# Performance work log

Hardware: AMD Instinct MI355X
Metric: run time of the kernel (lower is better)

## Reference

```python
"""Hybrid decoder trunk (2 layers) with Hymba-style parallel head groups.

Each layer: RMSNorm -> ONE combined input projection whose columns are partitioned
among three causal token mixers running in parallel on the same normalised input:
  A) multi-head latent attention (low-rank compressed q and kv, decoupled rotary key),
  B) differential attention (two softmax maps per head, difference weights the values,
     learned lambda, per-head RMSNorm scaled by (1 - lambda_init)),
  C) sliding-window (128) grouped-query attention with learned per-head sinks, in banded
     128-position blocks.
Head-group outputs are concatenated and passed through ONE output projection, added to the
residual; then RMSNorm -> dense SwiGLU FFN -> residual. A single T5 relative-position bias
table (32 causal log buckets x heads of B and C) is shared by both layers. 16 learned meta
tokens are prepended (positions 0..15) in a leading 128-slot block (slots 16..127 are
masked padding), so real tokens start exactly on a block boundary; they are dropped at the end.

Inputs: x (BATCH, SEQ, D_MODEL) float32 plus parameters (see setup_inputs).
Output: (BATCH, SEQ, D_MODEL).
"""
import math
import jax, jax.numpy as jnp
from jax import lax

D_MODEL = 1024
BATCH = 4
SEQ = 8192
DEPTH = 2

N_META = 16
BLK = 128
META_BLK = BLK

MLA_HEADS = 6
MLA_Q_RANK = 256
MLA_KV_RANK = 128
MLA_NOPE = 64
MLA_ROPE = 32
MLA_V = 64
ROPE_THETA = 10000.0

DIFF_HEADS = 4
DIFF_QK = 32
DIFF_V = 2 * DIFF_QK

SWA_HEADS = 6
SWA_KV_HEADS = 2
SWA_HD = 64
WINDOW = 128

REL_BUCKETS = 32
REL_MAX_DIST = 128
N_BIAS_HEADS = DIFF_HEADS + SWA_HEADS

D_FF = -(-(8 * D_MODEL) // (3 * 256)) * 256
NEG_INF = -1e30

IN_WIDTHS = (MLA_Q_RANK, MLA_KV_RANK, MLA_ROPE,
             DIFF_HEADS * 2 * DIFF_QK, DIFF_HEADS * 2 * DIFF_QK, DIFF_HEADS * DIFF_V,
             SWA_HEADS * SWA_HD, SWA_KV_HEADS * SWA_HD, SWA_KV_HEADS * SWA_HD)
D_IN = sum(IN_WIDTHS)
IN_OFFSETS = tuple(sum(IN_WIDTHS[:i + 1]) for i in range(len(IN_WIDTHS) - 1))
D_MIX = MLA_HEADS * MLA_V + DIFF_HEADS * DIFF_V + SWA_HEADS * SWA_HD


def rms_norm(x, g, eps=1e-6):
    xf = x.astype(jnp.float32)
    y = xf * lax.rsqrt(jnp.mean(xf * xf, axis=-1, keepdims=True) + eps)
    return (y * g.astype(jnp.float32)).astype(x.dtype)


def rotate(x, cos, sin):
    x1, x2 = jnp.split(x, 2, axis=-1)
    return jnp.concatenate([x1 * cos - x2 * sin, x2 * cos + x1 * sin], axis=-1)


def t5_bucket(q_pos, k_pos):
    """Causal T5 bucket of distance n = q_pos - k_pos >= 0."""
    n = jnp.maximum(q_pos - k_pos, 0)
    max_exact = REL_BUCKETS // 2
    nf = jnp.maximum(n, max_exact).astype(jnp.float32)
    large = max_exact + (jnp.log(nf / max_exact) / math.log(REL_MAX_DIST / max_exact)
                         * (REL_BUCKETS - max_exact)).astype(jnp.int32)
    large = jnp.minimum(large, REL_BUCKETS - 1)
    return jnp.where(n < max_exact, n, large)


def masked_softmax(logits, mask):
    z = jnp.where(mask, logits.astype(jnp.float32), NEG_INF)
    return jax.nn.softmax(z, axis=-1)


def mla_mixer(c_q, c_kv, k_rope, q_norm, w_qb, kv_norm, w_kvb, cos, sin, idx, valid):
    B, L, _ = c_q.shape
    q = (rms_norm(c_q, q_norm) @ w_qb).reshape(B, L, MLA_HEADS, MLA_NOPE + MLA_ROPE)
    q_nope = q[..., :MLA_NOPE]
    q_rot = rotate(q[..., MLA_NOPE:], cos[None, :, None], sin[None, :, None])
    kv = (rms_norm(c_kv, kv_norm) @ w_kvb).reshape(B, L, MLA_HEADS, MLA_NOPE + MLA_V)
    k_nope, v = kv[..., :MLA_NOPE], kv[..., MLA_NOPE:]
    k_rot = rotate(k_rope, cos[None], sin[None])
    scale = (MLA_NOPE + MLA_ROPE) ** -0.5

    def one_block(i):
        s = i * BLK
        qn = lax.dynamic_slice_in_dim(q_nope, s, BLK, axis=1)
        qr = lax.dynamic_slice_in_dim(q_rot, s, BLK, axis=1)
        logits = (jnp.einsum('bqhd,bkhd->bhqk', qn, k_nope)
                  + jnp.einsum('bqhd,bkd->bhqk', qr, k_rot)) * scale
        q_idx = s + jnp.arange(BLK)
        mask = (idx[None, :] <= q_idx[:, None]) & valid[None, :]
        p = masked_softmax(logits, mask).astype(v.dtype)
        return jnp.einsum('bhqk,bkhd->bqhd', p, v)

    out = lax.map(one_block, jnp.arange(L // BLK))
    return out.transpose(1, 0, 2, 3, 4).reshape(B, L, MLA_HEADS * MLA_V)


def diff_mixer(q, k, v, lam_p, sub_g, lam_init, bias_tab, pos, idx, valid):
    B, L, _ = q.shape
    q = q.reshape(B, L, DIFF_HEADS, 2, DIFF_QK)
    k = k.reshape(B, L, DIFF_HEADS, 2, DIFF_QK)
    v = v.reshape(B, L, DIFF_HEADS, DIFF_V)
    lp = lam_p.astype(jnp.float32)
    lam = jnp.exp(jnp.sum(lp[0] * lp[1])) - jnp.exp(jnp.sum(lp[2] * lp[3])) + lam_init
    scale = DIFF_QK ** -0.5

    def one_block(i):
        s = i * BLK
        qb = lax.dynamic_slice_in_dim(q, s, BLK, axis=1)
        q_idx = s + jnp.arange(BLK)
        q_pos = lax.dynamic_slice_in_dim(pos, s, BLK)
        bias = bias_tab[t5_bucket(q_pos[:, None], pos[None, :])]
        bias = bias.transpose(2, 0, 1).astype(jnp.float32)
        logits = jnp.einsum('bqhcd,bkhcd->bchqk', qb, k).astype(jnp.float32) * scale + bias[None, None]
        mask = (idx[None, :] <= q_idx[:, None]) & valid[None, :]
        p = masked_softmax(logits, mask)
        attn = (p[:, 0] - lam * p[:, 1]).astype(v.dtype)
        return jnp.einsum('bhqk,bkhd->bqhd', attn, v)

    out = lax.map(one_block, jnp.arange(L // BLK))
    out = out.transpose(1, 0, 2, 3, 4).reshape(B, L, DIFF_HEADS, DIFF_V)
    out = rms_norm(out, sub_g) * (1.0 - lam_init)
    return out.reshape(B, L, DIFF_HEADS * DIFF_V)


def swa_mixer(q, k, v, sinks, bias_tab, pos, real):
    B, L, _ = q.shape
    nb = L // BLK
    G, R = SWA_KV_HEADS, SWA_HEADS // SWA_KV_HEADS
    qb = q.reshape(B, nb, BLK, G, R, SWA_HD)
    kb = k.reshape(B, nb, BLK, G, SWA_HD)
    vb = v.reshape(B, nb, BLK, G, SWA_HD)

    def band(t, meta):
        prev = jnp.concatenate([t[:, :1], t[:, :-1]], axis=1)
        meta_b = jnp.broadcast_to(meta[:, None], (B, nb) + meta.shape[1:])
        return jnp.concatenate([meta_b, prev, t], axis=2)

    keys = band(kb, k.reshape(B, L, G, SWA_HD)[:, :N_META])
    vals = band(vb, v.reshape(B, L, G, SWA_HD)[:, :N_META])
    K = N_META + 2 * BLK
    blk = jnp.arange(nb)
    ar = jnp.arange(BLK)
    q_idx = blk[:, None] * BLK + ar[None, :]
    prev_idx = jnp.maximum(blk - 1, 0)[:, None] * BLK + ar[None, :]
    k_idx = jnp.concatenate([jnp.broadcast_to(jnp.arange(N_META), (nb, N_META)), prev_idx, q_idx], axis=1)
    in_band = jnp.arange(K) >= N_META
    q_pos, k_pos = pos[q_idx], pos[k_idx]
    causal = k_idx[:, None, :] <= q_idx[:, :, None]
    window_ok = (q_pos[:, :, None] - k_pos[:, None, :]) < WINDOW
    mask = causal & jnp.where(in_band[None, None, :], real[k_idx][:, None, :] & window_ok, True)
    bias = bias_tab[t5_bucket(q_pos[:, :, None], k_pos[:, None, :])]
    bias = bias.transpose(0, 3, 1, 2).reshape(nb, G, R, BLK, K).astype(jnp.float32)
    logits = jnp.einsum('bnqgrd,bnkgd->bngrqk', qb, keys).astype(jnp.float32) * (SWA_HD ** -0.5) + bias[None]
    logits = jnp.where(mask[None, :, None, None], logits, NEG_INF)
    sink = sinks.astype(jnp.float32).reshape(G, R)[None, None, :, :, None, None]
    m = jnp.maximum(jnp.max(logits, axis=-1, keepdims=True), sink)
    p = jnp.exp(logits - m)
    p = p / (jnp.sum(p, axis=-1, keepdims=True) + jnp.exp(sink - m))
    out = jnp.einsum('bngrqk,bnkgd->bnqgrd', p.astype(v.dtype), vals)
    return out.reshape(B, L, SWA_HEADS * SWA_HD)


def setup_inputs(seed: int = 0) -> dict:
    key = jax.random.key(seed)
    ks = jax.random.split(key, 20)
    n = jax.random.normal
    f32 = jnp.float32
    return {
        "x": n(ks[0], (BATCH, SEQ, D_MODEL), f32),
        "meta_tokens": n(ks[1], (N_META, D_MODEL), f32),
        "rel_bias": 0.5 * n(ks[2], (REL_BUCKETS, N_BIAS_HEADS), f32),
        "attn_norm": 1.0 + 0.02 * n(ks[3], (DEPTH, D_MODEL), f32),
        "w_in": n(ks[4], (DEPTH, D_MODEL, D_IN), f32) * D_MODEL ** -0.5,
        "mla_q_norm": 1.0 + 0.02 * n(ks[5], (DEPTH, MLA_Q_RANK), f32),
        "mla_w_qb": n(ks[6], (DEPTH, MLA_Q_RANK, MLA_HEADS * (MLA_NOPE + MLA_ROPE)), f32) * MLA_Q_RANK ** -0.5,
        "mla_kv_norm": 1.0 + 0.02 * n(ks[7], (DEPTH, MLA_KV_RANK), f32),
        "mla_w_kvb": n(ks[8], (DEPTH, MLA_KV_RANK, MLA_HEADS * (MLA_NOPE + MLA_V)), f32) * MLA_KV_RANK ** -0.5,
        "diff_lambda": 0.1 * n(ks[9], (DEPTH, 4, DIFF_QK), f32),
        "diff_subln": 1.0 + 0.02 * n(ks[10], (DEPTH, DIFF_V), f32),
        "swa_sinks": n(ks[11], (DEPTH, SWA_HEADS), f32),
        "w_out": n(ks[12], (DEPTH, D_MIX, D_MODEL), f32) * D_MIX ** -0.5,
        "ffn_norm": 1.0 + 0.02 * n(ks[13], (DEPTH, D_MODEL), f32),
        "w_gate": n(ks[14], (DEPTH, D_MODEL, D_FF), f32) * D_MODEL ** -0.5,
        "w_up": n(ks[15], (DEPTH, D_MODEL, D_FF), f32) * D_MODEL ** -0.5,
        "w_down": n(ks[16], (DEPTH, D_FF, D_MODEL), f32) * D_FF ** -0.5,
        "final_norm": 1.0 + 0.02 * n(ks[17], (D_MODEL,), f32),
    }


def reference(x, meta_tokens, rel_bias, attn_norm, w_in, mla_q_norm, mla_w_qb, mla_kv_norm, mla_w_kvb,
              diff_lambda, diff_subln, swa_sinks, w_out, ffn_norm, w_gate, w_up, w_down, final_norm):
    B = x.shape[0]
    meta = jnp.broadcast_to(meta_tokens.astype(x.dtype)[None], (B, N_META, D_MODEL))
    pad = jnp.zeros((B, META_BLK - N_META, D_MODEL), x.dtype)
    h = jnp.concatenate([meta, pad, x], axis=1)
    L = h.shape[1]
    idx = jnp.arange(L)
    real = idx >= META_BLK
    valid = real | (idx < N_META)
    pos = jnp.where(real, idx - META_BLK + N_META, jnp.minimum(idx, N_META - 1))
    inv_freq = ROPE_THETA ** (-jnp.arange(0, MLA_ROPE, 2, dtype=jnp.float32) / MLA_ROPE)
    ang = pos.astype(jnp.float32)[:, None] * inv_freq[None, :]
    cos, sin = jnp.cos(ang).astype(x.dtype), jnp.sin(ang).astype(x.dtype)
    bias_b, bias_c = rel_bias[:, :DIFF_HEADS], rel_bias[:, DIFF_HEADS:]

    for l in range(DEPTH):
        hn = rms_norm(h, attn_norm[l])
        proj = hn @ w_in[l]
        c_q, c_kv, k_rope, dq, dk, dv, sq, sk, sv = jnp.split(proj, IN_OFFSETS, axis=-1)
        y_a = mla_mixer(c_q, c_kv, k_rope, mla_q_norm[l], mla_w_qb[l], mla_kv_norm[l], mla_w_kvb[l],
                        cos, sin, idx, valid)
        lam_init = 0.8 - 0.6 * math.exp(-0.3 * l)
        y_b = diff_mixer(dq, dk, dv, diff_lambda[l], diff_subln[l], lam_init, bias_b, pos, idx, valid)
        y_c = swa_mixer(sq, sk, sv, swa_sinks[l], bias_c, pos, real)
        h = h + jnp.concatenate([y_a, y_b, y_c], axis=-1) @ w_out[l]
        hn = rms_norm(h, ffn_norm[l])
        h = h + (jax.nn.silu(hn @ w_gate[l]) * (hn @ w_up[l])) @ w_down[l]

    h = rms_norm(h, final_norm)
    return h[:, META_BLK:]
```

## Files before the change

### kernel.hip

```cpp
#include <hip/hip_runtime.h>
#include <hip/hip_cooperative_groups.h>
#include <cstdio>
#include <cstdint>
namespace cg = cooperative_groups;

typedef unsigned short bf16_t;
typedef short bf16x8 __attribute__((ext_vector_type(8)));
typedef float f32x4 __attribute__((ext_vector_type(4)));
typedef float f32x16 __attribute__((ext_vector_type(16)));
typedef unsigned u32x2 __attribute__((ext_vector_type(2)));
typedef unsigned u32x4 __attribute__((ext_vector_type(4)));
#define LAS __attribute__((address_space(3)))
typedef LAS unsigned char* ldsp_t;

constexpr int DM = 1024, SEQ = 8192, E = 8256  , NREAL = 32768, ROWS = 33024  ;
constexpr int DFF = 2816, N_IN = 2048, N_GU = 5632;
constexpr float LOG2E = 1.4426950408889634f;
constexpr float QSC_A = 0.10206207261596575f * LOG2E;
constexpr float QSC_D = 0.17677669529663687f * LOG2E;
constexpr float QSC_S = 0.125f * LOG2E;
constexpr float NEG = -1e30f;

constexpr size_t WS_CTL = 0;
constexpr size_t WS_ROPE = 4096;
// ... 375 lines not shown
#pragma unroll
      for (int rr = 0; rr < 16; ++rr) {
        const float a = bf2f(wv[rr].x & 0xffff), b = bf2f(wv[rr].x >> 16), c = bf2f(wv[rr].y & 0xffff), d = bf2f(wv[rr].y >> 16);
        const float ss = wave_sum(a * a + b * b + c * c + d * d);
        if (lane == 0) rsb[wid * 32 + r0 + rr] = rsqrtf(ss * (isq ? 1.0f / 256.0f : 1.0f / 128.0f) + 1e-6f);
      }
    }
    epi.brow = brow;
    if (isq) gemm_tile(cqkv, 512, wqb, 256, 256, brow, pn * BM, epi);
    else {
      ShiftEpi<EpiUp> sh2{&epi, 768};
      gemm_tile(cqkv + 256, 512, wkvb, 256, 256, brow, (pn - 3) * BM, sh2);
    }
  }
}

__device__ __forceinline__ void norm_phase(const float* H, const float* g, bf16_t* HN) {
  const int lane = ltid() & 63, gw = blockIdx.x * 8 + (ltid() >> 6), nw = gridDim.x * 8;
  f32x4 gv[4];
#pragma unroll
  for (int i = 0; i < 4; ++i) gv[i] = *(const f32x4*)(g + lane * 4 + 256 * i);
  for (int row = gw; row < NREAL + 64; row += 2 * nw) {
    const int row2 = row + nw < NREAL + 64 ? row + nw : row;
    const float* p = H + (size_t)row * DM + lane * 4; const float* p2 = H + (size_t)row2 * DM + lane * 4; f32x4 v[4], u[4]; float ss = 0.f, ss2 = 0.f;
#pragma unroll
    for (int i = 0; i < 4; ++i) { v[i] = *(const f32x4*)(p + 256 * i); u[i] = *(const f32x4*)(p2 + 256 * i); }
#pragma unroll
    for (int i = 0; i < 4; ++i) { ss += v[i][0] * v[i][0] + v[i][1] * v[i][1] + v[i][2] * v[i][2] + v[i][3] * v[i][3]; ss2 += u[i][0] * u[i][0] + u[i][1] * u[i][1] + u[i][2] * u[i][2] + u[i][3] * u[i][3]; }
    ss = wave_sum(ss); ss2 = wave_sum(ss2); const float rs = rsqrtf(ss * (1.0f / 1024.0f) + 1e-6f), rs2 = rsqrtf(ss2 * (1.0f / 1024.0f) + 1e-6f);
    bf16_t* q = HN + (size_t)row * DM + lane * 4; bf16_t* q2 = HN + (size_t)row2 * DM + lane * 4;
#pragma unroll
    for (int i = 0; i < 4; ++i) { store4bf(q + 256 * i, v[i] * rs * gv[i]); store4bf(q2 + 256 * i, u[i] * rs2 * gv[i]); }
  }
}
__device__ __forceinline__ void init_phase(const float* x, const float* meta, const float* g, float* H, bf16_t* HN) {
  const int lane = ltid() & 63, gw = blockIdx.x * 8 + (ltid() >> 6), nw = gridDim.x * 8;
  f32x4 gv[4];
#pragma unroll
  for (int i = 0; i < 4; ++i) gv[i] = *(const f32x4*)(g + lane * 4 + 256 * i);
  for (int row = gw; row < ROWS; row += nw) {
    const float* p = row < NREAL ? x + (size_t)row * DM : meta + (size_t)((row - NREAL) & 15) * DM; const bool live = row < NREAL + 64;
    p += lane * 4; f32x4 v[4]; float ss = 0.f;
#pragma unroll
    for (int i = 0; i < 4; ++i) { v[i] = live ? *(const f32x4*)(p + 256 * i) : (f32x4){0.f, 0.f, 0.f, 0.f}; ss += v[i][0] * v[i][0] + v[i][1] * v[i][1] + v[i][2] * v[i][2] + v[i][3] * v[i][3]; }
    ss = wave_sum(ss); const float rs = rsqrtf(ss * (1.0f / 1024.0f) + 1e-6f);
    float* hq = H + (size_t)row * DM + lane * 4; bf16_t* q = HN + (size_t)row * DM + lane * 4;
#pragma unroll
    for (int i = 0; i < 4; ++i) { *(f32x4*)(hq + 256 * i) = v[i]; store4bf(q + 256 * i, v[i] * rs * gv[i]); }
  }
}
__device__ __forceinline__ void final_phase(const float* H, const float* g, float* out) {
  const int lane = ltid() & 63, gw = blockIdx.x * 8 + (ltid() >> 6), nw = gridDim.x * 8;
  f32x4 gv[4];
#pragma unroll
  for (int i = 0; i < 4; ++i) gv[i] = *(const f32x4*)(g + lane * 4 + 256 * i);
  for (int row = gw; row < NREAL; row += 2 * nw) {
    const int row2 = row + nw < NREAL ? row + nw : row;
    const float* p = H + (size_t)row * DM + lane * 4; const float* p2 = H + (size_t)row2 * DM + lane * 4; f32x4 v[4], u[4]; float ss = 0.f, ss2 = 0.f;
#pragma unroll
    for (int i = 0; i < 4; ++i) { v[i] = *(const f32x4*)(p + 256 * i); u[i] = *(const f32x4*)(p2 + 256 * i); }
#pragma unroll
    for (int i = 0; i < 4; ++i) { ss += v[i][0] * v[i][0] + v[i][1] * v[i][1] + v[i][2] * v[i][2] + v[i][3] * v[i][3]; ss2 += u[i][0] * u[i][0] + u[i][1] * u[i][1] + u[i][2] * u[i][2] + u[i][3] * u[i][3]; }
    ss = wave_sum(ss); ss2 = wave_sum(ss2); const float rs = rsqrtf(ss * (1.0f / 1024.0f) + 1e-6f), rs2 = rsqrtf(ss2 * (1.0f / 1024.0f) + 1e-6f);
    float* q = out + (size_t)row * DM + lane * 4; float* q2 = out + (size_t)row2 * DM + lane * 4;
#pragma unroll
    for (int i = 0; i < 4; ++i) { *(f32x4*)(q + 256 * i) = v[i] * rs * gv[i]; *(f32x4*)(q2 + 256 * i) = u[i] * rs2 * gv[i]; }
  }
}

__device__ __forceinline__ int rowmap(int id, int n) { return id == 0 ? n : id == 1 ? (n < 416 ? n : n + 96) : id == 2 ? ((n >> 7) * 256 + (n & 127)) : ((n >> 7) * 256 + 128 + (n & 127)); }
__device__ __forceinline__ void wt_job(const float* __restrict__ W, int K, int N, bf16_t* __restrict__ Wt, int ldo, int mapid, const float* __restrict__ gain, int rot) {
  LAS float* tile = (LAS float*)lds_raw;
  const int tid = ltid(), ntk = K / 64, ntn = N / 32, tot = ntk * ntn;
  const int vb = (blockIdx.x + rot) % gridDim.x;
  const int n4 = tid & 7, k = tid >> 3;
  for (int t0 = vb * 4; t0 < tot; t0 += gridDim.x * 4) {
    f32x4 v[4];
#pragma unroll
    for (int j = 0; j < 4; ++j) { const int t = t0 + j; if (t < tot) { const int k0 = (t % ntk) * 64, n0 = (t / ntk) * 32;
        v[j] = *(const f32x4*)(W + (size_t)(k0 + k) * N + n0 + n4 * 4); if (gain) v[j] *= gain[k0 + k]; } }
#pragma unroll
    for (int j = 0; j < 4; ++j) if (t0 + j < tot) {
#pragma unroll
      for (int q = 0; q < 4; ++q) tile[j * 2080 + (n4 * 4 + q) * 65 + k] = v[j][q]; }
    __syncthreads();
#pragma unroll
    for (int h2 = 0; h2 < 2; ++h2) { const int j = (tid >> 8) + 2 * h2, t = t0 + j;
      if (t < tot) { const int k0 = (t % ntk) * 64, n0 = (t / ntk) * 32, n = (tid & 255) >> 3, kc = tid & 7; LAS const float* s = tile + j * 2080 + n * 65 + kc * 8; u32x4 w;
        w.x = cvt_pk_bf16(s[0], s[1]); w.y = cvt_pk_bf16(s[2], s[3]); w.z = cvt_pk_bf16(s[4], s[5]); w.w = cvt_pk_bf16(s[6], s[7]);
        *(u32x4*)(Wt + (size_t)rowmap(mapid, n0 + n) * ldo + k0 + kc * 8) = w; } }
    __syncthreads();
  }
}
__device__ __forceinline__ void zero_rows(bf16_t* p, int rows, int rowelems, int ld) {
  const int cpr = rowelems / 8, tot = rows * cpr;
  for (int i = blockIdx.x * 512 + ltid(); i < tot; i += gridDim.x * 512) { const int r = i / cpr, c = i % cpr; *(u32x4*)(p + (size_t)r * ld + c * 8) = (u32x4){0u, 0u, 0u, 0u}; }
}

__device__ __forceinline__ void prologue(const Params& P) {
  unsigned char* ws = P.ws; const int tid = ltid();
  if (blockIdx.x == 0 && tid < 64) {
    unsigned* ctl = (unsigned*)(ws + WS_CTL);
    if (tid < 8 || (tid >= 16 && tid < 48)) ctl[tid] = 0u;
#pragma unroll
    for (int l = 0; l < 2; ++l) {
      const float* lp = P.dlam + l * 128; float v = tid < 32 ? lp[tid] * lp[32 + tid] : lp[64 + tid - 32] * lp[96 + tid - 32];
      v += shx<16>(v); v += shx<8>(v); v += shx<4>(v); v += shx<2>(v); v += shx<1>(v);
      const float s01 = __builtin_bit_cast(float, __builtin_amdgcn_readlane(__builtin_bit_cast(int, v), 0)), s23 = __builtin_bit_cast(float, __builtin_amdgcn_readlane(__builtin_bit_cast(int, v), 32)); const float li = l == 0 ? 0.2f : 0.35550906f;
      if (tid == 0) ((float*)ctl)[8 + l] = __expf(s01) - __expf(s23) + li;
    }
  }
  { float2* rope = (float2*)(ws + WS_ROPE);
    for (int i = blockIdx.x * 512 + tid; i < 8208 * 16; i += gridDim.x * 512) { const float ang = (float)(i >> 4) * INVF[i & 15]; float s, c; sincosf(ang, &s, &c); rope[i] = make_float2(c, s); } }
  for (int l = 0; l < 2; ++l) {
    bf16_t* win = (bf16_t*)(ws + WS_WIN) + (size_t)l * N_IN * 1024; bf16_t* wqb = (bf16_t*)(ws + WS_WQB) + (size_t)l * 768 * 256; bf16_t* wkvb = (bf16_t*)(ws + WS_WKVB) + (size_t)l * 768 * 256;
    wt_job(P.w_in + (size_t)l * 1024 * 1824, 1024, 1824, win, 1024, 1, nullptr, 0);
    wt_job(P.w_gate + (size_t)l * 1024 * DFF, 1024, DFF, (bf16_t*)(ws + WS_WGU) + (size_t)l * N_GU * 1024, 1024, 2, nullptr, 144);
    wt_job(P.w_up + (size_t)l * 1024 * DFF, 1024, DFF, (bf16_t*)(ws + WS_WGU) + (size_t)l * N_GU * 1024, 1024, 3, nullptr, 16);
    wt_job(P.w_down + (size_t)l * DFF * 1024, DFF, 1024, (bf16_t*)(ws + WS_WDN) + (size_t)l * 1024 * DFF, DFF, 0, nullptr, 144);
    wt_job(P.w_out + (size_t)l * 1024 * 1024, 1024, 1024, (bf16_t*)(ws + WS_WOUT) + (size_t)l * 1024 * 1024, 1024, 0, nullptr, 16);
    wt_job(P.w_qb + (size_t)l * 256 * 576, 256, 576, wqb, 256, 0, P.q_norm + l * 256, 16);
    wt_job(P.w_kvb + (size_t)l * 128 * 768, 128, 768, wkvb, 256, 0, P.kv_norm + l * 128, 88);
    zero_rows(win + 416 * 1024, 96, 1024, 1024); zero_rows(win + 1920 * 1024, 128, 1024, 1024);
    zero_rows(wqb + 576 * 256, 192, 256, 256); zero_rows(wkvb + 128, 768, 128, 256);
  }
  zero_rows((bf16_t*)(ws + WS_KA) + 16 * 96, 24, 48 * 96, E * 96); zero_rows((bf16_t*)(ws + WS_VTA) + 16, 24 * 64, 48, E);
  zero_rows((bf16_t*)(ws + WS_KD) + 16 * 64, 16, 48 * 64, E * 64); zero_rows((bf16_t*)(ws + WS_VTD) + 16, 16 * 64, 48, E);
  zero_rows((bf16_t*)(ws + WS_KS) + 16 * 64, 8, 48 * 64, E * 64); zero_rows((bf16_t*)(ws + WS_VTS) + 16, 8 * 64, 48, E);
  init_phase(P.x, P.meta, P.attn_norm, (float*)(ws + WS_H), (bf16_t*)(ws + WS_HN));
}

struct SM { float m, l; f32x16 o0, o1; };

__device__ __forceinline__ float max3f(float a, float b, float c) { return __builtin_fmaxf(__builtin_fmaxf(a, b), c); }

constexpr float DEFER_THR = 8.0f;
__device__ __forceinline__ void softmax_tile(f32x16& s0, f32x16& s1, SM& st, float boff, ldsp_t vb, int hh, int r) {
  bf16x8 va0[2][2], va1[2][2];
#pragma unroll
  for (int kb = 0; kb < 2; ++kb)
#pragma unroll
    for (int s2 = 0; s2 < 2; ++s2) {
      va0[kb][s2] = *(LAS const bf16x8*)(vb + r * 144 + (kb * 32 + s2 * 16 + hh * 8) * 2);
      va1[kb][s2] = *(LAS const bf16x8*)(vb + (32 + r) * 144 + (kb * 32 + s2 * 16 + hh * 8) * 2);
    }
  float zmax = max3f(s0[0], s0[1], s0[2]);
#pragma unroll
  for (int k = 0; k < 6; ++k) zmax = max3f(zmax, s0[3 + 2 * k], s0[4 + 2 * k]);
  zmax = max3f(zmax, s0[15], s1[0]);
#pragma unroll
  for (int k = 0; k < 7; ++k) zmax = max3f(zmax, s1[1 + 2 * k], s1[2 + 2 * k]);
  zmax = fmaxf(zmax, s1[15]);
#pragma unroll
  for (int i = 0; i < 16; ++i) { s0[i] = __builtin_amdgcn_exp2f(s0[i]); s1[i] = __builtin_amdgcn_exp2f(s1[i]); }
  if (__any((zmax + boff > st.m + DEFER_THR) || (st.m != boff))) {
    const float zt = max32(zmax) + boff; const bool need = zt > st.m + DEFER_THR;
    const float mn = need ? zt : st.m, alpha = __builtin_amdgcn_exp2f(st.m - mn), f = __builtin_amdgcn_exp2f(__builtin_fminf(boff - mn, 120.f)); st.m = mn;
#pragma unroll
    for (int i = 0; i < 16; ++i) { s0[i] *= f; s1[i] *= f; st.o0[i] *= alpha; st.o1[i] *= alpha; }
    st.l *= alpha;
  }
  float ls = 0.f;
#pragma unroll
  for (int i = 0; i < 16; ++i) ls += s0[i] + s1[i];
  st.l += ls;
  bf16x8 pf[2][2];
#pragma unroll
  for (int s2 = 0; s2 < 2; ++s2) {
    u32x4 w0, w1;
    w0.x = cvt_pk_bf16(s0[8 * s2 + 0], s0[8 * s2 + 1]); w0.y = cvt_pk_bf16(s0[8 * s2 + 2], s0[8 * s2 + 3]); w0.z = cvt_pk_bf16(s0[8 * s2 + 4], s0[8 * s2 + 5]); w0.w = cvt_pk_bf16(s0[8 * s2 + 6], s0[8 * s2 + 7]);
    w1.x = cvt_pk_bf16(s1[8 * s2 + 0], s1[8 * s2 + 1]); w1.y = cvt_pk_bf16(s1[8 * s2 + 2], s1[8 * s2 + 3]); w1.z = cvt_pk_bf16(s1[8 * s2 + 4], s1[8 * s2 + 5]); w1.w = cvt_pk_bf16(s1[8 * s2 + 6], s1[8 * s2 + 7]);
    pf[0][s2] = __builtin_bit_cast(bf16x8, w0); pf[1][s2] = __builtin_bit_cast(bf16x8, w1);
  }
#pragma unroll
  for (int kb = 0; kb < 2; ++kb)
#pragma unroll
    for (int s2 = 0; s2 < 2; ++s2) {
      st.o0 = __builtin_amdgcn_mfma_f32_32x32x16_bf16(va0[kb][s2], pf[kb][s2], st.o0, 0, 0, 0);
      st.o1 = __builtin_amdgcn_mfma_f32_32x32x16_bf16(va1[kb][s2], pf[kb][s2], st.o1, 0, 0, 0);
    }
}

template <int MODE, bool lookup, int MK>
__device__ __forceinline__ void softmax_pv(f32x16& s0, f32x16& s1, SM& st, float boff, ldsp_t vb, LAS const float* tab, int t, int e_q, int posq, int hh, int r, bool mask_rt, float negv) {
  const bool need_mask = MK == 1 || (MK == 2 && mask_rt);
  const int ekb = 64 * t + 8 * hh, koff = t == 0 ? 0 : 48, klim = t == 0 ? 16 : 0x7fffffff;
  if (MODE != 0) {
    if (lookup) {
#pragma unroll
      for (int i = 0; i < 16; ++i) { const int ek = ekb + (i & 7) + 16 * (i >> 3); int n0 = posq - (ek - koff), n1 = n0 - 32; n0 = min(max(n0, 0), 128); n1 = min(max(n1, 0), 128); s0[i] += tab[n0]; s1[i] += tab[n1]; }
    }
  }
  if (need_mask) {
#pragma unroll
    for (int i = 0; i < 16; ++i) { const int ek0 = ekb + (i & 7) + 16 * (i >> 3), ek1 = ek0 + 32;
      const bool v0 = (ek0 <= e_q) && (ek0 < klim) && (MODE != 2 || t == 0 || (e_q - ek0 < 128));
      const bool v1 = (ek1 <= e_q) && (ek1 < klim) && (MODE != 2 || t == 0 || (e_q - ek1 < 128));
      s0[i] = v0 ? s0[i] : negv; s1[i] = v1 ? s1[i] : negv; }
  }
  softmax_tile(s0, s1, st, boff, vb, hh, r);
}

template <int MODE>
__device__ __forceinline__ void attn_item(const Params& P, int layer, int b, int h, int map, int qb) {
  constexpr int DK = MODE == 0 ? 96 : (MODE == 1 ? 32 : 64), KLD = MODE == 0 ? 96 : 64, NST = DK / 16, KSTR = DK * 2 + 16, CPR = DK / 8, KBUF = 64 * KSTR, VBUF = 64 * 144;
  constexpr int NKC = 64 * CPR, NLK = (NKC + 511) / 512;
  unsigned char* ws = P.ws;
  const int tid = ltid(), w = __builtin_amdgcn_readfirstlane(tid >> 6), lane = tid & 63, r = lane & 31, hh = lane >> 5;
  const ldsp_t lds = (ldsp_t)lds_raw;
  LAS float* tab = (LAS float*)(lds + 4 * KBUF + 4 * VBUF);
  const bf16_t *qp, *kp, *vp; int bcol = 0;
  if (MODE == 0) { qp = (const bf16_t*)(ws + WS_QA) + (size_t)(b * 6 + h) * E * 96; kp = (const bf16_t*)(ws + WS_KA) + (size_t)(b * 6 + h) * E * 96; vp = (const bf16_t*)(ws + WS_VTA) + (size_t)(b * 6 + h) * 64 * E; }
  else if (MODE == 1) { qp = (const bf16_t*)(ws + WS_QD) + (size_t)(b * 4 + h) * E * 64 + map * 32; kp = (const bf16_t*)(ws + WS_KD) + (size_t)(b * 4 + h) * E * 64 + map * 32; vp = (const bf16_t*)(ws + WS_VTD) + (size_t)(b * 4 + h) * 64 * E; bcol = h; }
  else { const int g = h / 3; qp = (const bf16_t*)(ws + WS_QS) + (size_t)(b * 6 + h) * E * 64; kp = (const bf16_t*)(ws + WS_KS) + (size_t)(b * 2 + g) * E * 64; vp = (const bf16_t*)(ws + WS_VTS) + (size_t)(b * 2 + g) * 64 * E; bcol = 4 + h; }
  const bool meta = qb < 0;
  const int eq0 = meta ? 0 : 64 + 256 * qb + 32 * w, e_q = eq0 + r;
  const bool active = !meta || w == 0, qvalid = !meta || (w == 0 && r < 16);
  const int posq = pos_of_e(e_q);
  if (MODE != 0) { if (tid < 129) tab[tid] = P.rel_bias[T5B[tid] * 10 + bcol] * LOG2E; }
  bf16x8 qf[NST];
#pragma unroll
  for (int s = 0; s < NST; ++s) qf[s] = qvalid ? *(const bf16x8*)(qp + (size_t)e_q * KLD + s * 16 + hh * 8) : (bf16x8){0, 0, 0, 0, 0, 0, 0, 0};
  int tstart = 1, ntl;
  if (meta) ntl = 1; else if (MODE == 2) { tstart = max(1, 4 * qb - 1); ntl = 4 * qb + 6 - tstart; } else ntl = 4 * qb + 5;
  SM sa;
  sa.m = NEG; sa.l = 0.f;
#pragma unroll
  for (int i = 0; i < 16; ++i) { sa.o0[i] = 0.f; sa.o1[i] = 0.f; }
  if (MODE == 2) { sa.m = P.sinks[layer * 6 + h] * LOG2E; sa.l = hh == 0 ? 1.f : 0.f; }
  float cfar = 0.f; if (MODE == 1) cfar = P.rel_bias[31 * 10 + bcol] * LOG2E;
  struct Stage { u32x4 k[NLK], v; };
  Stage stX, stY;
  auto issue = [&](Stage& st, int t) {
#pragma unroll
    for (int u = 0; u < NLK; ++u) { int c = tid + 512 * u; if (c >= NKC) c -= (NKC % 512 == 0 ? 512 : NKC % 512);
      const int row = c / CPR, cc = c % CPR; st.k[u] = *(const u32x4*)(kp + (size_t)(64 * t + row) * KLD + cc * 8); }
    { const int row = tid >> 3, cc = tid & 7; st.v = *(const u32x4*)(vp + (size_t)row * E + 64 * t + cc * 8); }
  };
  auto commit = [&](const Stage& st, int bufi) {
#pragma unroll
    for (int u = 0; u < NLK; ++u) { int c = tid + 512 * u; if (c >= NKC) c -= (NKC % 512 == 0 ? 512 : NKC % 512);
      const int row = c / CPR, cc = c % CPR; *(LAS u32x4*)(lds + bufi * KBUF + row * KSTR + cc * 16) = st.k[u]; }
    { const int row = tid >> 3, cc = tid & 7; *(LAS u32x4*)(lds + 4 * KBUF + bufi * VBUF + row * 144 + cc * 16) = st.v; }
  };
  auto tile_of = [&](int i) { return i == 0 ? 0 : tstart + i - 1; };
  auto skipf = [&](int t) { bool sk = !active; if (t > 0) { if (64 * t > eq0 + 31) sk = true; if (MODE == 2 && eq0 - (64 * t + 63) >= 128) sk = true; } return sk; };
  const int pr = (r & 0x13) | ((r & 4) << 1) | ((r & 8) >> 1);
  auto lookf = [&](int t) { return MODE != 0 && (t == 0 || MODE == 2 || (eq0 - (64 * t + 63) < 128)); };
  auto qk = [&](f32x16& s0, f32x16& s1, float& boff, int bufi, int t) {
    const ldsp_t kbuf = lds + bufi * KBUF;
    __builtin_amdgcn_s_setprio(1);
    boff = sa.m > -1e29f ? sa.m : 0.f;
    const float init = ((MODE == 1 && !lookf(t)) ? cfar : 0.f) - boff;
#pragma unroll
    for (int q = 0; q < 16; ++q) { s0[q] = init; s1[q] = init; }
#pragma unroll
    for (int s = 0; s < NST; ++s) {
      const bf16x8 a0 = *(LAS const bf16x8*)(kbuf + pr * KSTR + s * 32 + hh * 16);
      const bf16x8 a1 = *(LAS const bf16x8*)(kbuf + (32 + pr) * KSTR + s * 32 + hh * 16);
      s0 = __builtin_amdgcn_mfma_f32_32x32x16_bf16(a0, qf[s], s0, 0, 0, 0);
      s1 = __builtin_amdgcn_mfma_f32_32x32x16_bf16(a1, qf[s], s1, 0, 0, 0);
    }
    __builtin_amdgcn_sched_group_barrier(0x100, 4, 0);
#pragma unroll
    for (int s = 0; s < NST - 2; ++s) { __builtin_amdgcn_sched_group_barrier(0x8, 2, 0); __builtin_amdgcn_sched_group_barrier(0x100, 2, 0); }
    __builtin_amdgcn_sched_group_barrier(0x8, 4, 0);
    __builtin_amdgcn_s_setprio(0);
  };
  const int ntp = (ntl + 1) & ~1;
  auto tile_cl = [&](int i) { return tile_of(min(i, ntl - 1)); };
  issue(stX, 0); issue(stY, tile_cl(1)); commit(stX, 0); commit(stY, 1);
  issue(stY, tile_cl(2));
  issue(stX, tile_cl(3));
  __syncthreads();
  f32x16 sA0, sA1; float bA = 0.f;
  float negv = NEG; asm volatile("" : "+v"(negv));
#define ATT_STEP(i, ST, SLOT) { \
    const int t = tile_cl(i); \
    const bool sk = (i) >= ntl || skipf(t); \
    const bool need_mask = t == 0 || (64 * t + 63 > eq0) || (MODE == 2 && (eq0 + 31 - 64 * t >= 128)); \
    const bool lookup = lookf(t); \
    const ldsp_t vbuf = lds + 4 * KBUF + (SLOT) * VBUF; \
    if (!sk) { \
      qk(sA0, sA1, bA, (SLOT), t); \
      if (MODE == 0) softmax_pv<MODE, false, 2>(sA0, sA1, sa, bA, vbuf, tab, t, e_q, posq, hh, r, need_mask, negv); \
      else if (MODE == 2) softmax_pv<MODE, true, 2>(sA0, sA1, sa, bA, vbuf, tab, t, e_q, posq, hh, r, need_mask, negv); \
      else if (need_mask) softmax_pv<MODE, true, 1>(sA0, sA1, sa, bA, vbuf, tab, t, e_q, posq, hh, r, true, negv); \
      else if (lookup) softmax_pv<MODE, true, 0>(sA0, sA1, sa, bA, vbuf, tab, t, e_q, posq, hh, r, false, negv); \
      else softmax_pv<MODE, false, 0>(sA0, sA1, sa, bA, vbuf, tab, t, e_q, posq, hh, r, false, negv); \
    } \
    commit(ST, (SLOT) ^ 2);            \
    issue(ST, tile_cl((i) + 4)); }
  for (int i = 0; i < ntp; i += 2) {
    const int base = (i & 2);
    ATT_STEP(i, stY, base)
    ATT_STEP(i + 1, stX, base + 1)
    __syncthreads();
  }
#undef ATT_STEP
  const float la = sum32(sa.l), ia = 1.0f / la;
  if (qvalid) {
    const int row = meta ? NREAL + 16 * b + e_q : b * SEQ + (e_q - 64);
    if (MODE == 1) {
      float* yp = (float*)(ws + WS_DTMP) + ((size_t)map * ROWS + row) * 256 + h * 64 + 4 * hh;
#pragma unroll
      for (int g = 0; g < 4; ++g) {
        *(f32x4*)(yp + 8 * g) = (f32x4){sa.o0[4 * g] * ia, sa.o0[4 * g + 1] * ia, sa.o0[4 * g + 2] * ia, sa.o0[4 * g + 3] * ia};
        *(f32x4*)(yp + 32 + 8 * g) = (f32x4){sa.o1[4 * g] * ia, sa.o1[4 * g + 1] * ia, sa.o1[4 * g + 2] * ia, sa.o1[4 * g + 3] * ia};
      }
    } else {
      const int ycol = MODE == 0 ? h * 64 : 640 + h * 64;
      bf16_t* yp = (bf16_t*)(ws + WS_HN) + (size_t)row * DM + ycol + 4 * hh;
#pragma unroll
      for (int g = 0; g < 4; ++g) {
        store4bf(yp + 8 * g, (f32x4){sa.o0[4 * g] * ia, sa.o0[4 * g + 1] * ia, sa.o0[4 * g + 2] * ia, sa.o0[4 * g + 3] * ia});
        store4bf(yp + 32 + 8 * g, (f32x4){sa.o1[4 * g] * ia, sa.o1[4 * g + 1] * ia, sa.o1[4 * g + 2] * ia, sa.o1[4 * g + 3] * ia});
      }
    }
  }
}

constexpr int N_PAIR = 7 * 16, N_SWA = 32 * 24, N_META = 80, N_SMALL = N_SWA + N_META;
__device__ __forceinline__ void run_item(const Params& P, int layer, int type, int b, int h, int map, int qb) {
  if (type == 0) { if (EN & 8) attn_item<0>(P, layer, b, h, 0, qb); }
  else if (type == 1) { if (EN & 16) attn_item<1>(P, layer, b, h, map, qb); }
  else { if (EN & 32) attn_item<2>(P, layer, b, h, 0, qb); }
}
__device__ __forceinline__ void attn_phase(const Params& P, int layer) {
  unsigned* ctl = (unsigned*)(P.ws + WS_CTL);
  LAS volatile int* slot = (LAS volatile int*)(lds_raw + SLOT_OFF);
  const int xcd = blockIdx.x & 7;
  for (int probe = 0; probe < 8; ++probe) {
    const int q = (xcd + probe) & 7;
    for (;;) {
      __syncthreads();
      if (ltid() == 0) *slot = (int)atomicAdd(ctl + 16 + layer * 8 + q, 1u);
      __syncthreads();
      const int idx = __builtin_amdgcn_readfirstlane(*slot);
      if (idx >= N_PAIR) break;
      const int c = q + 8 * (idx >> 4), p = idx & 15;
      int type, b, h, map;
      if (c < 32) { type = 1; b = c >> 3; h = (c >> 1) & 3; map = c & 1; } else { type = 0; b = (c - 32) / 6; h = (c - 32) % 6; map = 0; }
      for (int half = 0; half < 2; ++half) run_item(P, layer, type, b, h, map, half ? p : 31 - p);
    }
  }
  for (;;) {
    __syncthreads();
    if (ltid() == 0) *slot = (int)atomicAdd(ctl + 32 + layer, 1u);
    __syncthreads();
    const int idx = __builtin_amdgcn_readfirstlane(*slot);
    if (idx >= N_SMALL) break;
    if (idx < N_SWA) { const int qb = idx / 24, rem = idx % 24; run_item(P, layer, 2, rem / 6, rem % 6, 0, qb); }
    else { const int j = idx - N_SWA;
      if (j < 24) run_item(P, layer, 0, j / 6, j % 6, 0, -1); else if (j < 56) { const int k = j - 24; run_item(P, layer, 1, k >> 3, (k >> 1) & 3, k & 1, -1); } else { const int k = j - 56; run_item(P, layer, 2, k / 6, k % 6, 0, -1); } }
  }
}

__device__ __forceinline__ void diff_combine(const Params& P, int layer) {
  const int lane = ltid() & 63, gw = blockIdx.x * 8 + (ltid() >> 6), nw = gridDim.x * 8;
  const float lam = ((const float*)(P.ws + WS_CTL))[8 + layer], li = layer == 0 ? 0.2f : 0.35550906f;
  const f32x4 g = *(const f32x4*)(P.subln + layer * 64 + (lane & 15) * 4);
  const float* d0 = (const float*)(P.ws + WS_DTMP); const float* d1 = d0 + (size_t)ROWS * 256;
  for (int row = gw; row < NREAL + 64; row += nw) {
    const f32x4 a = *(const f32x4*)(d0 + (size_t)row * 256 + lane * 4), b = *(const f32x4*)(d1 + (size_t)row * 256 + lane * 4);
    f32x4 y = a - b * lam;
    float ss = y[0] * y[0] + y[1] * y[1] + y[2] * y[2] + y[3] * y[3];
    ss += shx<8>(ss); ss += shx<4>(ss); ss += shx<2>(ss); ss += shx<1>(ss);
    const float rs = rsqrtf(ss * (1.0f / 64.0f) + 1e-6f) * (1.0f - li);
    store4bf((bf16_t*)(P.ws + WS_HN) + (size_t)row * DM + 384 + lane * 4, y * rs * g);
  }
}

__global__ void __launch_bounds__(512) mega(Params P) {
  cg::grid_group grid = cg::this_grid();
  unsigned char* ws = P.ws;
  if (EN & 1) prologue(P);
  grid.sync();
  float* H = (float*)(ws + WS_H); bf16_t* HN = (bf16_t*)(ws + WS_HN); bf16_t* CQKV = (bf16_t*)(ws + WS_CQKV);
  const float2* rope = (const float2*)(ws + WS_ROPE);
  for (int l = 0; l < 2; ++l) {
    if (l > 0) { norm_phase(H, P.attn_norm + l * DM, HN); grid.sync(); }
    { EpiIn e; e.cqkv = CQKV; e.ka = (bf16_t*)(ws + WS_KA); e.qd = (bf16_t*)(ws + WS_QD); e.kd = (bf16_t*)(ws + WS_KD); e.vtd = (bf16_t*)(ws + WS_VTD);
      e.qs = (bf16_t*)(ws + WS_QS); e.ks = (bf16_t*)(ws + WS_KS); e.vts = (bf16_t*)(ws + WS_VTS); e.rope = rope;
      if (EN & 2) gemm_phase(HN, DM, (const bf16_t*)(ws + WS_WIN) + (size_t)l * N_IN * 1024, 1024, NREAL, N_IN, 1024, e); }
    grid.sync();
    { EpiUp e; e.qa = (bf16_t*)(ws + WS_QA); e.ka = (bf16_t*)(ws + WS_KA); e.vta = (bf16_t*)(ws + WS_VTA); e.rope = rope; e.brow = 0; e.rs_direct = 0.f; e.use_direct = 0;
      if (EN & 4) up_phase(CQKV, (const bf16_t*)(ws + WS_WQB) + (size_t)l * 768 * 256, (const bf16_t*)(ws + WS_WKVB) + (size_t)l * 768 * 256, e); }
    grid.sync();
    attn_phase(P, l);
    grid.sync();
    diff_combine(P, l);
    grid.sync();
    if (EN & 64) { EpiResid e; e.H = H; gemm_phase(HN, DM, (const bf16_t*)(ws + WS_WOUT) + (size_t)l * 1024 * 1024, 1024, NREAL, 1024, 1024, e); }
    grid.sync();
    norm_phase(H, P.ffn_norm + l * DM, HN);
    grid.sync();
    if (EN & 128) { EpiGU e; e.act = (bf16_t*)(ws + WS_ACT); gemm_phase(HN, DM, (const bf16_t*)(ws + WS_WGU) + (size_t)l * N_GU * 1024, 1024, NREAL, N_GU, 1024, e); }
    grid.sync();
    if (EN & 256) { EpiResid e; e.H = H; gemm_phase((const bf16_t*)(ws + WS_ACT), DFF, (const bf16_t*)(ws + WS_WDN) + (size_t)l * 1024 * DFF, DFF, NREAL, 1024, DFF, e); }
    grid.sync();
  }
  final_phase(H, P.final_norm, P.out);
}

extern "C" void kernel_launch(void* const* d_in, const int* in_sizes, int n_in, void* d_out, int out_size, void* d_ws, size_t ws_size, hipStream_t stream) {
  static int grid_blocks = 0;
  if (!grid_blocks) {
    int dev = 0, cus = 0, per_cu = 0;
    (void)hipGetDevice(&dev);
    (void)hipDeviceGetAttribute(&cus, hipDeviceAttributeMultiprocessorCount, dev);
    (void)hipFuncSetAttribute((const void*)mega, hipFuncAttributeMaxDynamicSharedMemorySize, LDS_BYTES);
    (void)hipOccupancyMaxActiveBlocksPerMultiprocessor(&per_cu, (const void*)mega, 512, LDS_BYTES);
    if (per_cu < 1) per_cu = 1;
    grid_blocks = cus * per_cu;
    if (ws_size < WS_END) { fprintf(stderr, "workspace too small: %zu < %zu\n", ws_size, (size_t)WS_END); }
  }
  Params p{};
  const float** pp = (const float**)&p;
  for (int i = 0; i < 18; ++i) pp[i] = (const float*)d_in[i];
  p.out = (float*)d_out; p.ws = (unsigned char*)d_ws;
  void* args[] = {&p};
  hipError_t e = hipLaunchCooperativeKernel((const void*)mega, dim3(grid_blocks), dim3(512), args, LDS_BYTES, stream);
  if (e != hipSuccess) fprintf(stderr, "cooperative launch failed: %s (grid %d)\n", hipGetErrorString(e), grid_blocks);
}
```

Before: 4.180 ms.

## Fuse differential-attention combine into attention epilogue via LDS stash of map-0 output

The two softmax maps of each differential-attention head now run back-to-back in the same block. Map 0's normalised output is stashed in LDS, and map 1 combines it with lambda, applies the per-head RMSNorm and writes bf16 straight into the mixer buffer. This removes the fp32 DTMP round-trip, the separate diff_combine phase and one grid-wide sync per layer. The work-queue indexing is rebuilt so diff items are paired per head and MLA items are redistributed, which changes load balance and makes diff items longer.

```diff
diff --git a/kernel.hip b/kernel.hip
--- a/kernel.hip
+++ b/kernel.hip
@@ -701,12 +701,6 @@
   if (qvalid) {
     const int row = meta ? NREAL + 16 * b + e_q : b * SEQ + (e_q - 64);
     if (MODE == 1) {
-      float* yp = (float*)(ws + WS_DTMP) + ((size_t)map * ROWS + row) * 256 + h * 64 + 4 * hh;
-#pragma unroll
-      for (int g = 0; g < 4; ++g) {
-        *(f32x4*)(yp + 8 * g) = (f32x4){sa.o0[4 * g] * ia, sa.o0[4 * g + 1] * ia, sa.o0[4 * g + 2] * ia, sa.o0[4 * g + 3] * ia};
-        *(f32x4*)(yp + 32 + 8 * g) = (f32x4){sa.o1[4 * g] * ia, sa.o1[4 * g + 1] * ia, sa.o1[4 * g + 2] * ia, sa.o1[4 * g + 3] * ia};
-      }
     } else {
       const int ycol = MODE == 0 ? h * 64 : 640 + h * 64;
       bf16_t* yp = (bf16_t*)(ws + WS_HN) + (size_t)row * DM + ycol + 4 * hh;
@@ -717,9 +711,34 @@
       }
     }
   }
-}
-
-constexpr int N_PAIR = 7 * 16, N_SWA = 32 * 24, N_META = 80, N_SMALL = N_SWA + N_META;
+  if (MODE == 1) {
+    LAS float* stash = (LAS float*)(lds + 4 * KBUF + 4 * VBUF + 1024) + (size_t)w * 32 * 64 + lane;
+    if (map == 0) {
+#pragma unroll
+      for (int i = 0; i < 16; ++i) { stash[i * 64] = sa.o0[i] * ia; stash[(16 + i) * 64] = sa.o1[i] * ia; }
+    } else {
+      const float lam = ((const float*)(ws + WS_CTL))[8 + layer], li = layer == 0 ? 0.2f : 0.35550906f, ib = lam * ia;
+      f32x16 y0, y1; float ss = 0.f;
+#pragma unroll
+      for (int i = 0; i < 16; ++i) { y0[i] = stash[i * 64] - sa.o0[i] * ib; y1[i] = stash[(16 + i) * 64] - sa.o1[i] * ib; ss += y0[i] * y0[i] + y1[i] * y1[i]; }
+      ss = sum32(ss);
+      const float rs = rsqrtf(ss * (1.0f / 64.0f) + 1e-6f) * (1.0f - li);
+      const float* sg = P.subln + layer * 64 + 4 * hh;
+      if (qvalid) {
+        const int row = meta ? NREAL + 16 * b + e_q : b * SEQ + (e_q - 64);
+        bf16_t* yp = (bf16_t*)(ws + WS_HN) + (size_t)row * DM + 384 + h * 64 + 4 * hh;
+#pragma unroll
+        for (int g = 0; g < 4; ++g) {
+          const f32x4 g0 = *(const f32x4*)(sg + 8 * g), g1 = *(const f32x4*)(sg + 32 + 8 * g);
+          store4bf(yp + 8 * g, (f32x4){y0[4 * g] * rs * g0[0], y0[4 * g + 1] * rs * g0[1], y0[4 * g + 2] * rs * g0[2], y0[4 * g + 3] * rs * g0[3]});
+          store4bf(yp + 32 + 8 * g, (f32x4){y1[4 * g] * rs * g1[0], y1[4 * g + 1] * rs * g1[1], y1[4 * g + 2] * rs * g1[2], y1[4 * g + 3] * rs * g1[3]});
+        }
+      }
+    }
+  }
+}
+
+constexpr int N_PAIR = 96, N_SWA = 32 * 24, N_META = 64, N_SMALL = N_SWA + N_META;
 __device__ __forceinline__ void run_item(const Params& P, int layer, int type, int b, int h, int map, int qb) {
   if (type == 0) { if (EN & 8) attn_item<0>(P, layer, b, h, 0, qb); }
   else if (type == 1) { if (EN & 16) attn_item<1>(P, layer, b, h, map, qb); }
@@ -737,10 +756,12 @@
       __syncthreads();
       const int idx = __builtin_amdgcn_readfirstlane(*slot);
       if (idx >= N_PAIR) break;
-      const int c = q + 8 * (idx >> 4), p = idx & 15;
-      int type, b, h, map;
-      if (c < 32) { type = 1; b = c >> 3; h = (c >> 1) & 3; map = c & 1; } else { type = 0; b = (c - 32) / 6; h = (c - 32) % 6; map = 0; }
-      for (int half = 0; half < 2; ++half) run_item(P, layer, type, b, h, map, half ? p : 31 - p);
+      const int p = idx & 15; int type, b, h, nh = 2, qs = -1;
+      if (idx < 32) { const int c2 = q + 8 * (idx >> 4); type = 1; b = c2 >> 2; h = c2 & 3; }
+      else if (idx < 64) { const int cm = q + 8 * ((idx - 32) >> 4); type = 0; b = cm / 6; h = cm % 6; }
+      else { const int cm = q + 16; type = 0; b = cm / 6; h = cm % 6; nh = 1; qs = 95 - idx; }
+      for (int half = 0; half < nh; ++half) { const int qb = nh == 1 ? qs : (half ? p : 31 - p); const int nm = type == 1 ? 2 : 1;
+        for (int mp = 0; mp < nm; ++mp) run_item(P, layer, type, b, h, mp, qb); }
     }
   }
   for (;;) {
@@ -751,7 +772,7 @@
     if (idx >= N_SMALL) break;
     if (idx < N_SWA) { const int qb = idx / 24, rem = idx % 24; run_item(P, layer, 2, rem / 6, rem % 6, 0, qb); }
     else { const int j = idx - N_SWA;
-      if (j < 24) run_item(P, layer, 0, j / 6, j % 6, 0, -1); else if (j < 56) { const int k = j - 24; run_item(P, layer, 1, k >> 3, (k >> 1) & 3, k & 1, -1); } else { const int k = j - 56; run_item(P, layer, 2, k / 6, k % 6, 0, -1); } }
+      if (j < 24) run_item(P, layer, 0, j / 6, j % 6, 0, -1); else if (j < 40) { const int k = j - 24; for (int mp = 0; mp < 2; ++mp) run_item(P, layer, 1, k >> 2, k & 3, mp, -1); } else { const int k = j - 40; run_item(P, layer, 2, k / 6, k % 6, 0, -1); } }
   }
 }
 
@@ -788,8 +809,6 @@
     grid.sync();
     attn_phase(P, l);
     grid.sync();
-    diff_combine(P, l);
-    grid.sync();
     if (EN & 64) { EpiResid e; e.H = H; gemm_phase(HN, DM, (const bf16_t*)(ws + WS_WOUT) + (size_t)l * 1024 * 1024, 1024, NREAL, 1024, 1024, e); }
     grid.sync();
     norm_phase(H, P.ffn_norm + l * DM, HN);
```

Result: faster. 4.095 ms (-2.0%).
